# Performance work log

Measured on AMD Instinct MI355X. Metric: run time of the kernel, lower is better.

The kernel has to match this reference:

```python
import math
import jax, jax.numpy as jnp
from jax import lax
import numpy as np

D_MODEL = 1024
BATCH = 8
SEQ = 4096
DEPTH = 2
DEC_BATCH = 8
DEC_SEQ = 2048

GRID_W = 64
HEAD_DIM = 64
MIX_WIDTH = D_MODEL
Q_BLOCK = 128
NORM_EPS = 1e-6
A_HEADS = 4
A_KV_HEADS = 2
A_THETA = 10000.0
B_HEADS = 4
B_SUB = HEAD_DIM // 2
B_ROT = B_SUB // 4
PARTIAL_THETA = 500000.0
C_HEADS = 4
RET_THETA = 10000.0
RET_CHUNK = 128
D_HEADS = 4
W_LORA = 64
A_LORA = 64
G_LORA = 128
WKV_GN_EPS = 64e-5
D_FF = ((-(-8 * D_MODEL // 3) + 255) // 256) * 256

A_W = A_HEADS * HEAD_DIM
A_KV_W = A_KV_HEADS * HEAD_DIM
B_W = B_HEADS * HEAD_DIM
C_W = C_HEADS * HEAD_DIM
D_W = D_HEADS * HEAD_DIM
A_COLS = A_W + 2 * A_KV_W
B_COLS = 3 * B_W
C_COLS = 4 * C_W
D_SPLITS = (D_W, D_W, D_W, W_LORA, W_LORA, A_LORA, G_LORA)
D_COLS = 3 * D_W + 2 * W_LORA + A_LORA + G_LORA
IN_COLS = A_COLS + B_COLS + C_COLS + D_COLS
GROUP_OFFS = (A_COLS, A_COLS + B_COLS, A_COLS + B_COLS + C_COLS)


def _rms(x, gain, eps=NORM_EPS):
    xf = x.astype(jnp.float32)
    y = xf * lax.rsqrt(jnp.mean(xf * xf, axis=-1, keepdims=True) + eps)
    return (y * gain.astype(jnp.float32)).astype(x.dtype)


def _split(z, sizes):
    offs = [int(o) for o in np.cumsum(sizes)[:-1]]
    return jnp.split(z, offs, axis=-1)


def _angles(pos, rot_dim, theta):
    inv = theta ** (-jnp.arange(0, rot_dim, 2, dtype=jnp.float32) / rot_dim)
    return pos.astype(jnp.float32)[:, None] * inv[None, :]


def _rotate(x, ang):
    half = x.shape[-1] // 2
    x1, x2 = x[..., :half], x[..., half:]
    c = jnp.cos(ang)[None, :, None, :].astype(x.dtype)
    s = jnp.sin(ang)[None, :, None, :].astype(x.dtype)
    return jnp.concatenate([x1 * c - x2 * s, x2 * c + x1 * s], axis=-1)


def _mixer_gqa(z, q_gain, k_gain, row_idx, col_idx):
    bn, t, _ = z.shape
    q, k, v = _split(z, (A_W, A_KV_W, A_KV_W))
    q = _rms(q.reshape(bn, t, A_HEADS, HEAD_DIM), q_gain)
    k = _rms(k.reshape(bn, t, A_KV_HEADS, HEAD_DIM), k_gain)
    v = v.reshape(bn, t, A_KV_HEADS, HEAD_DIM)
    half = HEAD_DIM // 2
    ang_r = _angles(row_idx, half, A_THETA)
    ang_c = _angles(col_idx, half, A_THETA)

    def axial(x):
        return jnp.concatenate([_rotate(x[..., :half], ang_r), _rotate(x[..., half:], ang_c)], axis=-1)

    q, k = axial(q), axial(k)
    g = A_HEADS // A_KV_HEADS
    nb = t // Q_BLOCK
    qb = q.reshape(bn, nb, Q_BLOCK, A_KV_HEADS, g, HEAD_DIM).transpose(1, 0, 3, 4, 2, 5)
    kt = k.transpose(0, 2, 1, 3)
    vt = v.transpose(0, 2, 1, 3)
    scale = HEAD_DIM ** -0.5

    def block(qblk):
        s = jnp.einsum('bhgqd,bhkd->bhgqk', qblk, kt).astype(jnp.float32) * scale
        p = jax.nn.softmax(s, axis=-1).astype(vt.dtype)
        return jnp.einsum('bhgqk,bhkd->bhgqd', p, vt)

    o = lax.map(block, qb)
    return o.transpose(1, 0, 4, 2, 3, 5).reshape(bn, t, A_W)


def _mixer_diff(z, lam_params, subln_gain, pos, lam_init):
    bn, t, _ = z.shape
    q, k, v = _split(z, (B_W, B_W, B_W))
    q = q.reshape(bn, t, 2 * B_HEADS, B_SUB)
    k = k.reshape(bn, t, 2 * B_HEADS, B_SUB)
    v = v.reshape(bn, t, B_HEADS, HEAD_DIM)
    ang = _angles(pos, B_ROT, PARTIAL_THETA)

    def partial_rope(x):
        return jnp.concatenate([_rotate(x[..., :B_ROT], ang), x[..., B_ROT:]], axis=-1)

    q, k = partial_rope(q), partial_rope(k)
    lp = lam_params.astype(jnp.float32)
    lam = jnp.exp(jnp.sum(lp[0] * lp[1])) - jnp.exp(jnp.sum(lp[2] * lp[3])) + lam_init
    nb = t // Q_BLOCK
    qb = q.reshape(bn, nb, Q_BLOCK, 2 * B_HEADS, B_SUB).transpose(1, 0, 3, 2, 4)
    kt = k.transpose(0, 2, 1, 3)
    vt = v.transpose(0, 2, 1, 3)
    scale = B_SUB ** -0.5

    def block(qblk):
        s = jnp.einsum('bhqd,bhkd->bhqk', qblk, kt).astype(jnp.float32) * scale
        p = jax.nn.softmax(s, axis=-1)
        p = p.reshape(p.shape[0], B_HEADS, 2, p.shape[2], p.shape[3])
        a = p[:, :, 0] - lam * p[:, :, 1]
        return jnp.einsum('bhqk,bhkd->bhqd', a.astype(vt.dtype), vt)

    o = lax.map(block, qb)
    o = o.transpose(1, 0, 3, 2, 4).reshape(bn, t, B_HEADS, HEAD_DIM)
    o = _rms(o, subln_gain) * (1.0 - lam_init)
    return o.reshape(bn, t, B_W)


def _retention_dir(q, k, v, log_gamma):
    bn, h, t, d = q.shape
    c = RET_CHUNK
    n = t // c
    qc = q.reshape(bn, h, n, c, d)
    kc = k.reshape(bn, h, n, c, d)
    vc = v.reshape(bn, h, n, c, d)
    i = jnp.arange(c, dtype=jnp.float32)
    lg = log_gamma.astype(jnp.float32)[:, None]
    diff = i[:, None] - i[None, :]
    dmask = jnp.where(diff >= 0, jnp.exp(lg[:, :, None] * jnp.maximum(diff, 0.0)), 0.0)
    inner = jnp.einsum('bhnid,bhnjd->bhnij', qc, kc) * dmask[None, :, None].astype(q.dtype)
    o_inner = jnp.einsum('bhnij,bhnje->bhnie', inner, vc)
    k_dec = jnp.exp(lg * (c - 1 - i))
    kv = jnp.einsum('bhnjd,bhnje->bhnde', kc * k_dec[None, :, None, :, None].astype(q.dtype), vc)
    g_chunk = jnp.exp(log_gamma.astype(jnp.float32) * c)[None, :, None, None]

    def step(state, kv_c):
        return g_chunk * state + kv_c, state

    s0 = jnp.zeros((bn, h, d, d), jnp.float32)
    _, states = lax.scan(step, s0, kv.transpose(2, 0, 1, 3, 4).astype(jnp.float32))
    states = states.transpose(1, 2, 0, 3, 4).astype(q.dtype)
    q_dec = jnp.exp(lg * (i + 1.0))
    cross = jnp.einsum('bhnid,bhnde->bhnie', qc * q_dec[None, :, None, :, None].astype(q.dtype), states)
    return (o_inner + cross).reshape(bn, h, t, d)


def _mixer_retention(z, gn_gain, pos, lg_fwd, lg_bwd):
    bn, t, _ = z.shape
    q, k, v, g = _split(z, (C_W, C_W, C_W, C_W))
    ang = _angles(pos, HEAD_DIM, RET_THETA)
    q = _rotate(q.reshape(bn, t, C_HEADS, HEAD_DIM), ang).transpose(0, 2, 1, 3)
    k = (_rotate(k.reshape(bn, t, C_HEADS, HEAD_DIM), ang) * (HEAD_DIM ** -0.5)).transpose(0, 2, 1, 3)
    v = v.reshape(bn, t, C_HEADS, HEAD_DIM).transpose(0, 2, 1, 3)
    fwd = _retention_dir(q, k, v, lg_fwd)
    bwd = jnp.flip(_retention_dir(jnp.flip(q, 2), jnp.flip(k, 2), jnp.flip(v, 2), lg_bwd), 2)
    o = (fwd + bwd).transpose(0, 2, 1, 3)
    o = _rms(o, gn_gain.reshape(C_HEADS, HEAD_DIM))
    return o.reshape(bn, t, C_W) * jax.nn.silu(g)


def _wkv7(r, w, k, v, kk, b, reverse):
    bn, t, h, n = r.shape
    xs = (r.transpose(1, 0, 2, 3), w.transpose(1, 0, 2, 3), k.transpose(1, 0, 2, 3),
          v.transpose(1, 0, 2, 3), kk.transpose(1, 0, 2, 3), b.transpose(1, 0, 2, 3))

    def step(state, xs_t):
        r_t, w_t, k_t, v_t, kk_t, b_t = xs_t
        sa = jnp.einsum('bhvk,bhk->bhv', state, -kk_t)
        state = state * w_t[:, :, None, :] + sa[..., None] * b_t[:, :, None, :] + v_t[..., None] * k_t[:, :, None, :]
        return state, jnp.einsum('bhvk,bhk->bhv', state, r_t)

    _, y = lax.scan(step, jnp.zeros((bn, h, n, n), jnp.float32), xs, reverse=reverse)
    return y.transpose(1, 0, 2, 3)


def _mixer_rwkv7(z, mu_prev, mu_next, w0, w_up, a0, a_up, g_up, k_k, k_a, r_k, gn_w, gn_b):
    bn, t, _ = z.shape
    z_prev = jnp.pad(z[:, :-1], ((0, 0), (1, 0), (0, 0)))
    z_next = jnp.pad(z[:, 1:], ((0, 0), (0, 1), (0, 0)))
    u = z + mu_prev * (z_prev - z) + mu_next * (z_next - z)
    r, k, v, wdf, wdb, ad, gd = _split(u, D_SPLITS)
    f32 = jnp.float32

    def decay(wd, w0_d, w_up_d):
        w = -jax.nn.softplus(-(w0_d + jnp.tanh(wd) @ w_up_d).astype(f32)) - 0.5
        return jnp.exp(-jnp.exp(w)).reshape(bn, t, D_HEADS, HEAD_DIM)

    dec_f = decay(wdf, w0[0], w_up[0])
    dec_b = decay(wdb, w0[1], w_up[1])
    a = jax.nn.sigmoid((a0 + ad @ a_up).astype(f32)).reshape(bn, t, D_HEADS, HEAD_DIM)
    g = (jax.nn.sigmoid(gd) @ g_up).astype(f32)
    rh = r.astype(f32).reshape(bn, t, D_HEADS, HEAD_DIM)
    kh = k.astype(f32).reshape(bn, t, D_HEADS, HEAD_DIM)
    vh = v.astype(f32).reshape(bn, t, D_HEADS, HEAD_DIM)
    kk = kh * k_k.astype(f32).reshape(D_HEADS, HEAD_DIM)
    kk = kk / jnp.maximum(jnp.sqrt(jnp.sum(kk * kk, axis=-1, keepdims=True)), 1e-12)
    kh = kh * (1.0 + (a - 1.0) * k_a.astype(f32).reshape(D_HEADS, HEAD_DIM))
    b = kk * a
    y = _wkv7(rh, dec_f, kh, vh, kk, b, False) + _wkv7(rh, dec_b, kh, vh, kk, b, True)
    mean = jnp.mean(y, axis=-1, keepdims=True)
    var = jnp.mean((y - mean) ** 2, axis=-1, keepdims=True)
    yn = (y - mean) * lax.rsqrt(var + WKV_GN_EPS) * gn_w.astype(f32).reshape(D_HEADS, HEAD_DIM) \
        + gn_b.astype(f32).reshape(D_HEADS, HEAD_DIM)
    yn = yn + jnp.sum(rh * kh * r_k.astype(f32), axis=-1, keepdims=True) * vh
    return (yn.reshape(bn, t, D_W) * g).astype(z.dtype)


def _trunk(x, p):
    bn, t, _ = x.shape
    rows = t // GRID_W
    row_idx = jnp.repeat(jnp.arange(rows), GRID_W)
    col_idx = jnp.tile(jnp.arange(GRID_W), rows)
    pos = jnp.arange(t)
    lg_fwd = jnp.log1p(-jnp.exp2(-5.0 - jnp.arange(C_HEADS, dtype=jnp.float32)))
    lg_bwd = lg_fwd[::-1]
    for l in range(DEPTH):
        h = _rms(x, p['norm_mix_pre'][l])
        z = h @ p['w_in'][l]
        z_a, z_b, z_c, z_d = jnp.split(z, list(GROUP_OFFS), axis=-1)
        lam_init = 0.8 - 0.6 * math.exp(-0.3 * l)
        o_a = _mixer_gqa(z_a, p['a_q_gain'][l], p['a_k_gain'][l], row_idx, col_idx)
        o_b = _mixer_diff(z_b, p['b_lambda'][l], p['b_subln_gain'][l], pos, lam_init)
        o_c = _mixer_retention(z_c, p['c_gn_gain'][l], pos, lg_fwd, lg_bwd)
        o_d = _mixer_rwkv7(z_d, p['d_mu_prev'][l], p['d_mu_next'][l], p['d_w0'][l], p['d_w_up'][l],
                           p['d_a0'][l], p['d_a_up'][l], p['d_g_up'][l], p['d_k_k'][l], p['d_k_a'][l],
                           p['d_r_k'][l], p['d_gn_w'][l], p['d_gn_b'][l])
        mix = jnp.concatenate([o_a, o_b, o_c, o_d], axis=-1) @ p['w_out'][l]
        x = x + _rms(mix, p['norm_mix_post'][l])
        h = _rms(x, p['norm_ffn_pre'][l])
        f = (jax.nn.silu(h @ p['ffn_w_gate'][l]) * (h @ p['ffn_w_up'][l])) @ p['ffn_w_down'][l]
        x = x + _rms(f, p['norm_ffn_post'][l])
    return x


def setup_inputs(seed: int = 0) -> dict:
    key = jax.random.key(seed)
# ... rest of the reference not shown
```

## Files before the change

kernel.hip:

```cpp
#include <hip/hip_runtime.h>
#include <hip/hip_cooperative_groups.h>
#include <cstdio>
#include <cstdint>
namespace cg = cooperative_groups;

#define DI __device__ __forceinline__
typedef unsigned short bf16_t;
typedef short bf16x8 __attribute__((ext_vector_type(8)));
typedef float f32x2 __attribute__((ext_vector_type(2)));
typedef float f32x4 __attribute__((ext_vector_type(4)));
typedef float f32x16 __attribute__((ext_vector_type(16)));
typedef unsigned u32x2 __attribute__((ext_vector_type(2)));
typedef unsigned u32x4 __attribute__((ext_vector_type(4)));
typedef __bf16 bf16x2_t __attribute__((ext_vector_type(2)));

constexpr int M0 = 32768, MT = 49152, DM = 1024, NIN = 3392, NINP = 3456, DFF = 2816;
constexpr int A_Q = 0, A_K = 256, A_V = 384, B_Q = 512, B_K = 768, B_V = 1024, C_Q = 1280, C_K = 1536, C_V = 1792, C_G = 2048, D_0 = 2304;
constexpr int PITCH = 144;
constexpr size_t PLANE = (size_t)MT * 256;
constexpr int LDS_BYTES = 73728;
constexpr float LOG2E = 1.4426950408889634f;
constexpr float EPS = 1e-6f;

enum { I_XP = 0, I_XS, I_NMPRE, I_NMPOST, I_NFPRE, I_NFPOST, I_WIN, I_WOUT, I_AQG, I_AKG, I_BLAM, I_BSUB, I_CGN, I_DMUP, I_DMUN, I_DW0, I_DWUP,
       I_DA0, I_DAUP, I_DGUP, I_DKK, I_DKA, I_DRK, I_DGNW, I_DGNB, I_FG, I_FU, I_FD };

struct Params {
  const float* in[28];
  float* out;
  bf16_t* z;
  bf16_t* pl;
  bf16_t* wtin;
  bf16_t* wtout;
  f32x2* tabC;
  f32x2* tabB;
  f32x2* tabA;
  int* ctr;
};

DI int opaque(int x) { asm volatile("" : "+v"(x)); return x; }
DI int opaque_s(int x) { asm volatile("" : "+s"(x)); return x; }
DI float bf2f(bf16_t v) { return __uint_as_float(((unsigned)v) << 16); }
DI float bflo(unsigned w) { return __uint_as_float(w << 16); }
DI float bfhi(unsigned w) { return __uint_as_float(w & 0xffff0000u); }
DI unsigned pk(float lo, float hi) { f32x2 v = {lo, hi}; bf16x2_t b = __builtin_convertvector(v, bf16x2_t); return __builtin_bit_cast(unsigned, b); }
DI bf16_t f2bf(float x) { return (bf16_t)(pk(x, 0.f) & 0xffffu); }
DI float dppf(float x, const int ctrl) { return x; }
#define DPPF(x, ctrl) __int_as_float(__builtin_amdgcn_update_dpp(0, __float_as_int(x), (ctrl), 0xF, 0xF, true))
DI float wave_sum(float v) {
  v += DPPF(v, 0xB1);
  v += DPPF(v, 0x4E);
  v += DPPF(v, 0x141);
  v += DPPF(v, 0x140);
  const int vi = __float_as_int(v);
  return (__int_as_float(__builtin_amdgcn_readlane(vi, 0)) + __int_as_float(__builtin_amdgcn_readlane(vi, 16))) +
         (__int_as_float(__builtin_amdgcn_readlane(vi, 32)) + __int_as_float(__builtin_amdgcn_readlane(vi, 48)));
}
DI float dpp_xor1(float x) { return __int_as_float(__builtin_amdgcn_update_dpp(0, __float_as_int(x), 0xB1, 0xF, 0xF, true)); }
DI float dpp_xor2(float x) { return __int_as_float(__builtin_amdgcn_update_dpp(0, __float_as_int(x), 0x4E, 0xF, 0xF, true)); }
DI float dpp_hmir(float x) { return __int_as_float(__builtin_amdgcn_update_dpp(0, __float_as_int(x), 0x141, 0xF, 0xF, true)); }
DI float red8(float x) { x += dpp_xor1(x); x += dpp_xor2(x); x += dpp_hmir(x); return x; }
DI float fexp2(float x) { return __builtin_amdgcn_exp2f(x); }
DI void seq_info(int s, int& row0, int& T) { if (s < 8) { row0 = s * 4096; T = 4096; } else { row0 = M0 + (s - 8) * 2048; T = 2048; } }
DI void row_info(int r, int& t, int& T) { if (r < M0) { t = r & 4095; T = 4096; } else { t = (r - M0) & 2047; T = 2048; } }
#define MFMA32(a, b, c) __builtin_amdgcn_mfma_f32_32x32x16_bf16((a), (b), (c), 0, 0, 0)

DI void conv_T(char* lds, const float* __restrict__ W, int K, int N, bf16_t* __restrict__ Wt, int mode, int tile) {
  float* t = (float*)lds;
  const int tid0 = opaque(threadIdx.x);
  const int ntn = N >> 6, kt = tile / ntn, nt = tile - kt * ntn, k0 = kt << 6, n0 = nt << 6;
#pragma unroll 4
  for (int i = 0; i < 16; ++i) { const int idx = tid0 + 256 * i, k = idx >> 6, n = idx & 63; t[k * 65 + n] = W[(size_t)(k0 + k) * N + n0 + n]; }
  __syncthreads();
#pragma unroll 4
  for (int i = 0; i < 8; ++i) {
    const int idx = tid0 + 256 * i, n = idx >> 5, k = (idx & 31) * 2, j = n0 + n;
    const int rho = (mode == 0) ? j : ((j >> 6) * 128 + ((j >> 5) & 1) * 64 + (mode - 1) * 32 + (j & 31));
    *(unsigned*)(Wt + (size_t)rho * K + k0 + k) = pk(t[k * 65 + n], t[(k + 1) * 65 + n]);
  }
  __syncthreads();
}

DI void row_phase(const float* __restrict__ xin, float* __restrict__ xout, const bf16_t* addsrc, const float* __restrict__ gpost,
                  const float* __restrict__ gpre, bf16_t* hout, int lane_in) {
  const int lane = opaque(lane_in);
  f32x4 x[4];
#pragma unroll
  for (int i = 0; i < 4; ++i) x[i] = *(const f32x4*)(xin + i * 256 + lane * 4);
  if (addsrc) {
    f32x4 m[4]; float ss = 0.f;
#pragma unroll
    for (int i = 0; i < 4; ++i) { const u32x2 w = *(const u32x2*)(addsrc + i * 256 + lane * 4); m[i] = (f32x4){bflo(w.x), bfhi(w.x), bflo(w.y), bfhi(w.y)};
      ss += m[i][0] * m[i][0] + m[i][1] * m[i][1] + m[i][2] * m[i][2] + m[i][3] * m[i][3]; }
    ss = wave_sum(ss); const float rs = rsqrtf(ss * (1.0f / 1024.0f) + EPS);
#pragma unroll
    for (int i = 0; i < 4; ++i) { const f32x4 g = *(const f32x4*)(gpost + i * 256 + lane * 4); x[i] += m[i] * rs * g; }
  }
#pragma unroll
  for (int i = 0; i < 4; ++i) *(f32x4*)(xout + i * 256 + lane * 4) = x[i];
  if (gpre) {
    float ss = 0.f;
#pragma unroll
    for (int i = 0; i < 4; ++i) ss += x[i][0] * x[i][0] + x[i][1] * x[i][1] + x[i][2] * x[i][2] + x[i][3] * x[i][3];
    ss = wave_sum(ss); const float rs = rsqrtf(ss * (1.0f / 1024.0f) + EPS);
#pragma unroll
    for (int i = 0; i < 4; ++i) { const f32x4 g = *(const f32x4*)(gpre + i * 256 + lane * 4); const f32x4 hv = x[i] * rs * g;
      u32x2 w; w.x = pk(hv[0], hv[1]); w.y = pk(hv[2], hv[3]); *(u32x2*)(hout + i * 256 + lane * 4) = w; }
  }
}

DI void row_phase2(const float* __restrict__ xinA, const float* __restrict__ xinB, float* __restrict__ xoutA, float* __restrict__ xoutB, const bf16_t* addA, const bf16_t* addB,
                   const float* __restrict__ gpost, const float* __restrict__ gpre, bf16_t* houtA, bf16_t* houtB, int lane_in) {
  const int lane = opaque(lane_in);
  f32x4 x[2][4]; u32x2 aw[2][4];
#pragma unroll
  for (int i = 0; i < 4; ++i) { x[0][i] = *(const f32x4*)(xinA + i * 256 + lane * 4); x[1][i] = *(const f32x4*)(xinB + i * 256 + lane * 4); }
  if (addA) {
#pragma unroll
    for (int i = 0; i < 4; ++i) { aw[0][i] = *(const u32x2*)(addA + i * 256 + lane * 4); aw[1][i] = *(const u32x2*)(addB + i * 256 + lane * 4); }
#pragma unroll
    for (int r = 0; r < 2; ++r) {
      f32x4 m[4]; float ss = 0.f;
#pragma unroll
      for (int i = 0; i < 4; ++i) { const u32x2 w = aw[r][i]; m[i] = (f32x4){bflo(w.x), bfhi(w.x), bflo(w.y), bfhi(w.y)};
        ss += m[i][0] * m[i][0] + m[i][1] * m[i][1] + m[i][2] * m[i][2] + m[i][3] * m[i][3]; }
      ss = wave_sum(ss); const float rs = rsqrtf(ss * (1.0f / 1024.0f) + EPS);
#pragma unroll
      for (int i = 0; i < 4; ++i) { const f32x4 g = *(const f32x4*)(gpost + i * 256 + lane * 4); x[r][i] += m[i] * rs * g; }
    }
  }
#pragma unroll
  for (int i = 0; i < 4; ++i) { *(f32x4*)(xoutA + i * 256 + lane * 4) = x[0][i]; *(f32x4*)(xoutB + i * 256 + lane * 4) = x[1][i]; }
  if (gpre) {
#pragma unroll
    for (int r = 0; r < 2; ++r) {
      float ss = 0.f;
#pragma unroll
      for (int i = 0; i < 4; ++i) ss += x[r][i][0] * x[r][i][0] + x[r][i][1] * x[r][i][1] + x[r][i][2] * x[r][i][2] + x[r][i][3] * x[r][i][3];
      ss = wave_sum(ss); const float rs = rsqrtf(ss * (1.0f / 1024.0f) + EPS);
      bf16_t* ho = r == 0 ? houtA : houtB;
#pragma unroll
      for (int i = 0; i < 4; ++i) { const f32x4 g = *(const f32x4*)(gpre + i * 256 + lane * 4); const f32x4 hv = x[r][i] * rs * g;
        u32x2 w; w.x = pk(hv[0], hv[1]); w.y = pk(hv[2], hv[3]); *(u32x2*)(ho + i * 256 + lane * 4) = w; }
    }
  }
}

struct ASrc { const bf16_t* b0; const bf16_t* b1; const bf16_t* b2; const bf16_t* b3; int s0, s1, s2, s3; int shift; };

struct EpiStore { bf16_t* out; int ldc; int nmax;
  DI void operator()(const f32x16 (&acc)[2][2], int mb, int nb, int n0, int wc, int l31, int h) const {
#pragma unroll
    for (int mf = 0; mf < 2; ++mf) { bf16_t* rp = out + (size_t)(mb + mf * 32 + l31) * ldc;
#pragma unroll
      for (int nf = 0; nf < 2; ++nf) { if (nb + nf * 32 < nmax) {
#pragma unroll
        for (int g = 0; g < 4; ++g) { u32x2 v; v.x = pk(acc[mf][nf][4 * g], acc[mf][nf][4 * g + 1]); v.y = pk(acc[mf][nf][4 * g + 2], acc[mf][nf][4 * g + 3]);
          *(u32x2*)(rp + nb + nf * 32 + 8 * g + 4 * h) = v; } } } }
  } };
struct EpiSwiGLU { bf16_t* out;
  DI void operator()(const f32x16 (&acc)[2][2], int mb, int nb, int n0, int wc, int l31, int h) const {
    const int hc = (n0 >> 7) * 64 + wc * 32;
#pragma unroll
    for (int mf = 0; mf < 2; ++mf) { bf16_t* rp = out + (size_t)(mb + mf * 32 + l31) * DFF + hc;
#pragma unroll
      for (int g = 0; g < 4; ++g) { float r[4];
#pragma unroll
        for (int e = 0; e < 4; ++e) { const float gt = acc[mf][0][4 * g + e], up = acc[mf][1][4 * g + e]; r[e] = gt / (1.0f + __expf(-gt)) * up; }
        u32x2 v; v.x = pk(r[0], r[1]); v.y = pk(r[2], r[3]); *(u32x2*)(rp + 8 * g + 4 * h) = v; } }
  } };

struct EpiIn { bf16_t* z; char* lds; const float* qg; const float* kg; const f32x2* tabA; const f32x2* tabB; const f32x2* tabC;
  DI void operator()(f32x16 (&acc)[2][2], int mb, int nb, int n0, int wc, int l31, int h) const {
    if (nb >= NIN) return;
    const bool isv = (nb >= A_V && nb < B_Q) || (nb >= B_V && nb < C_Q) || (nb >= C_V && nb < C_G);
    if (isv) {
      const int wv = (threadIdx.x >> 6);
      bf16_t* img = (bf16_t*)(lds + 32768 + wv * 9216);
#pragma unroll
      for (int mf = 0; mf < 2; ++mf)
#pragma unroll
        for (int nf = 0; nf < 2; ++nf)
#pragma unroll
          for (int i = 0; i < 16; ++i) { const int d = nf * 32 + (i & 3) + 8 * (i >> 2) + 4 * h; img[d * 72 + mf * 32 + l31] = f2bf(acc[mf][nf][i]); }
      __builtin_amdgcn_s_waitcnt(0xc07f);
      const int ln = l31 + 32 * h;
#pragma unroll
      for (int i = 0; i < 8; ++i) { const int q = ln + 64 * i, d = q >> 3, c8 = q & 7;
        const u32x4 v = *(const u32x4*)(img + d * 72 + c8 * 8); *(u32x4*)(z + (size_t)(mb + d) * NIN + nb + c8 * 8) = v; }
      return;
    }
#pragma unroll
    for (int mf = 0; mf < 2; ++mf) {
      const int row = mb + mf * 32 + l31; int t, T; row_info(row, t, T);
      if (nb < A_V) {
        const bool isq = nb < A_K; const float* gn = isq ? qg : kg;
        float ss = 0.f;
#pragma unroll
        for (int nf = 0; nf < 2; ++nf)
#pragma unroll
          for (int i = 0; i < 16; ++i) ss += acc[mf][nf][i] * acc[mf][nf][i];
        ss += __shfl_xor(ss, 32);
        const float rs = rsqrtf(ss * (1.0f / 64.0f) + EPS) * (isq ? 0.125f * LOG2E : 1.0f);
#pragma unroll
        for (int nf = 0; nf < 2; ++nf) {
          const int pos = nf == 0 ? (t >> 6) : (t & 63);
#pragma unroll
          for (int g = 0; g < 4; ++g)
#pragma unroll
            for (int e = 0; e < 4; ++e) acc[mf][nf][4 * g + e] *= rs * gn[nf * 32 + 8 * g + 4 * h + e];
#pragma unroll
          for (int g = 0; g < 2; ++g)
#pragma unroll
            for (int e = 0; e < 4; ++e) { const f32x2 cs = tabA[pos * 16 + 8 * g + 4 * h + e];
              const float x1 = acc[mf][nf][4 * g + e], x2 = acc[mf][nf][4 * (g + 2) + e];
              acc[mf][nf][4 * g + e] = x1 * cs.x - x2 * cs.y; acc[mf][nf][4 * (g + 2) + e] = x2 * cs.x + x1 * cs.y; }
        }
      } else if (nb >= B_Q && nb < B_V) {
        const bool isq = nb < B_K;
#pragma unroll
        for (int nf = 0; nf < 2; ++nf) {
#pragma unroll
          for (int e = 0; e < 4; ++e) { const f32x2 cs = tabB[t * 4 + e]; const float v = acc[mf][nf][e]; const float o = __shfl_xor(v, 32);
            acc[mf][nf][e] = (h == 0) ? (v * cs.x - o * cs.y) : (v * cs.x + o * cs.y); }
          if (isq) {
#pragma unroll
            for (int i = 0; i < 16; ++i) acc[mf][nf][i] *= 0.17677669529663687f * LOG2E; }
        }
      } else if (nb >= C_Q && nb < C_V) {
        const float sc = nb < C_K ? 1.0f : 0.125f;
#pragma unroll
        for (int g = 0; g < 4; ++g)
#pragma unroll
          for (int e = 0; e < 4; ++e) { const f32x2 cs = tabC[t * 32 + 8 * g + 4 * h + e]; const float x1 = acc[mf][0][4 * g + e], x2 = acc[mf][1][4 * g + e];
            acc[mf][0][4 * g + e] = (x1 * cs.x - x2 * cs.y) * sc; acc[mf][1][4 * g + e] = (x2 * cs.x + x1 * cs.y) * sc; }
      }
      bf16_t* rp = z + (size_t)row * NIN + nb;
#pragma unroll
      for (int nf = 0; nf < 2; ++nf)
#pragma unroll
        for (int g = 0; g < 4; ++g) { u32x2 v; v.x = pk(acc[mf][nf][4 * g], acc[mf][nf][4 * g + 1]); v.y = pk(acc[mf][nf][4 * g + 2], acc[mf][nf][4 * g + 3]);
          *(u32x2*)(rp + nf * 32 + 8 * g + 4 * h) = v; }
    }
  } };

// ... 401 lines not shown
        for (int s2 = 0; s2 < 2; ++s2) { u32x4 u; u.x = pk(st[kf][8 * s2], st[kf][8 * s2 + 1]); u.y = pk(st[kf][8 * s2 + 2], st[kf][8 * s2 + 3]);
          u.z = pk(st[kf][8 * s2 + 4], st[kf][8 * s2 + 5]); u.w = pk(st[kf][8 * s2 + 6], st[kf][8 * s2 + 7]); pf[kf * 2 + s2] = __builtin_bit_cast(bf16x8, u); }
#pragma unroll
      for (int df = 0; df < 2; ++df)
#pragma unroll
        for (int ksx = 0; ksx < 4; ++ksx) { const bf16x8 vfr = *(const bf16x8*)(vs + (df * 32 + l31) * PITCH + ksx * 32 + h * 16); o[mp][df] = MFMA32(vfr, pf[ksx], o[mp][df]); }
    }
  };
  if constexpr (MODE == 1) {
    AT_GLOAD(0, 0); AT_LSTORE(0, 0); __syncthreads();
#pragma unroll 1
    for (int t = 0; t < nt; ++t) {
      if (t + 1 < nt) AT_GLOAD(t + 1, 0);
      const char* ks = lds + (t & 1) * 18432;
      body(ks, ks + 9216, t);
      if (t + 1 < nt) AT_LSTORE((t + 1) & 1, 0);
      __syncthreads();
    }
  } else {
    AT_GLOAD(0, 0); AT_GLOAD(1, 1); AT_LSTORE(0, 0); __syncthreads();
#pragma unroll 1
    for (int t2 = 0; t2 < nt; t2 += 2) {
      if (t2 + 2 < nt) AT_GLOAD(t2 + 2, 0);
      body(lds, lds + 9216, t2);
      AT_LSTORE(1, 1);
      __syncthreads();
      if (t2 + 3 < nt) AT_GLOAD(t2 + 3, 1);
      body(lds + 18432, lds + 18432 + 9216, t2 + 1);
      if (t2 + 2 < nt) AT_LSTORE(0, 0);
      __syncthreads();
    }
  }
#undef AT_GLOAD
#undef AT_LSTORE
  f32x16 r[2];
  if (MODE == 0) {
    const float l = l_run[0] + __shfl_xor(l_run[0], 32); const float inv = 1.0f / l;
#pragma unroll
    for (int df = 0; df < 2; ++df) r[df] = o[0][df] * inv;
  } else if (MODE == 1) {
    const float* lp = p.in[I_BLAM] + layer * 128;
    float s01 = 0.f, s23 = 0.f;
    for (int i = 0; i < 32; ++i) { s01 += lp[i] * lp[32 + i]; s23 += lp[64 + i] * lp[96 + i]; }
    const float lam_init = 0.8f - 0.6f * expf(-0.3f * (float)layer);
    const float lam = expf(s01) - expf(s23) + lam_init;
    const float l0 = l_run[0] + __shfl_xor(l_run[0], 32), l1 = l_run[NMAP - 1] + __shfl_xor(l_run[NMAP - 1], 32);
    const float i0 = 1.0f / l0, i1 = lam / l1;
    float ss = 0.f;
#pragma unroll
    for (int df = 0; df < 2; ++df) { r[df] = o[0][df] * i0 - o[NMAP - 1][df] * i1;
#pragma unroll
      for (int i = 0; i < 16; ++i) ss += r[df][i] * r[df][i]; }
    ss += __shfl_xor(ss, 32);
    const float rs = rsqrtf(ss * (1.0f / 64.0f) + EPS) * (1.0f - lam_init);
    const float* sg = p.in[I_BSUB] + layer * 64;
#pragma unroll
    for (int df = 0; df < 2; ++df)
#pragma unroll
      for (int i = 0; i < 16; ++i) r[df][i] *= rs * sg[df * 32 + (i & 3) + 8 * (i >> 2) + 4 * h];
  } else {
    float ss = 0.f;
#pragma unroll
    for (int df = 0; df < 2; ++df)
#pragma unroll
      for (int i = 0; i < 16; ++i) ss += o[0][df][i] * o[0][df][i];
    ss += __shfl_xor(ss, 32);
    const float rs = rsqrtf(ss * (1.0f / 64.0f) + EPS);
    const float* gg = p.in[I_CGN] + layer * 256 + head * 64;
    const bf16_t* zg = p.z + (size_t)(row0 + qi) * NIN + C_G + head * 64;
#pragma unroll
    for (int df = 0; df < 2; ++df)
#pragma unroll
      for (int g = 0; g < 4; ++g) { const u32x2 gw = *(const u32x2*)(zg + df * 32 + 8 * g + 4 * h);
        const float gv[4] = {bflo(gw.x), bfhi(gw.x), bflo(gw.y), bfhi(gw.y)};
#pragma unroll
        for (int e = 0; e < 4; ++e) { const float x = gv[e]; r[df][4 * g + e] = o[0][df][4 * g + e] * rs * gg[df * 32 + 8 * g + 4 * h + e] * (x / (1.0f + __expf(-x))); } }
  }
#pragma unroll
  for (int df = 0; df < 2; ++df)
#pragma unroll
    for (int g = 0; g < 4; ++g) { u32x2 v; v.x = pk(r[df][4 * g], r[df][4 * g + 1]); v.y = pk(r[df][4 * g + 2], r[df][4 * g + 3]); *(u32x2*)(zq + df * 32 + 8 * g + 4 * h) = v; }
}

template <int MODE>
DI void attn3_item(char* lds, const Params& p, int layer, int seq, int head, int qt) {
  const int tid = opaque(threadIdx.x), lane = tid & 63, w = tid >> 6, l31 = lane & 31, h = lane >> 5;
  layer = opaque_s(layer); seq = opaque_s(seq); head = opaque_s(head); qt = opaque_s(qt);
  int row0, T; seq_info(seq, row0, T);
  const int QC = (MODE == 0 ? A_Q : C_Q) + head * 64;
  const int KC = MODE == 0 ? A_K + (head >> 1) * 64 : C_K + head * 64;
  const int VC = MODE == 0 ? A_V + (head >> 1) * 64 : C_V + head * 64;
  const int qw0 = qt * 256 + w * 64;
  bf16x8 qf[2][4];
#pragma unroll
  for (int qi = 0; qi < 2; ++qi)
#pragma unroll
    for (int s = 0; s < 4; ++s) qf[qi][s] = *(const bf16x8*)(p.z + (size_t)(row0 + qw0 + qi * 32 + l31) * NIN + QC + s * 16 + h * 8);
  const int srow = tid >> 3, sc8 = tid & 7;
  const bf16_t* kbase = p.z + (size_t)(row0 + srow) * NIN + KC + sc8 * 8;
  const bf16_t* vbase = p.z + (size_t)(row0 + srow) * NIN + VC + sc8 * 8;
  u32x4 rk[2], rv[2];
  const int nt = T >> 6;
  const int prow = (l31 & 19) | ((l31 & 4) << 1) | ((l31 & 8) >> 1);
#define A3_GLOAD(t) do { _Pragma("unroll") for (int i_ = 0; i_ < 2; ++i_) { const size_t off_ = (size_t)((t) * 64 + 32 * i_) * NIN; rk[i_] = *(const u32x4*)(kbase + off_); rv[i_] = *(const u32x4*)(vbase + off_); } } while (0)
#define A3_LSTORE(buf) do { char* ks_ = lds + (buf) * 18432; char* vs_ = ks_ + 9216; \
    _Pragma("unroll") for (int i_ = 0; i_ < 2; ++i_) { *(u32x4*)(ks_ + (srow + 32 * i_) * PITCH + sc8 * 16) = rk[i_]; *(u32x4*)(vs_ + (srow + 32 * i_) * PITCH + sc8 * 16) = rv[i_]; } } while (0)
  f32x16 o[2][2];
  float m_run[2], l_run[2];
#pragma unroll
  for (int a = 0; a < 2; ++a) { m_run[a] = -INFINITY; l_run[a] = 0.f;
#pragma unroll
    for (int b = 0; b < 2; ++b)
#pragma unroll
      for (int i = 0; i < 16; ++i) o[a][b][i] = 0.f; }
  float lf = 0.f, lb = 0.f;
  if (MODE == 2) { lf = log2f(1.0f - exp2f(-5.0f - (float)head)); lb = log2f(1.0f - exp2f(-5.0f - (float)(3 - head))); }
  A3_GLOAD(0); A3_LSTORE(0); __syncthreads();
#pragma unroll 1
  for (int t = 0; t < nt; ++t) {
    if (t + 1 < nt) A3_GLOAD(t + 1);
    const char* ks = lds + (t & 1) * 18432; const char* vs = ks + 9216;
    f32x16 st[2][2];
#pragma unroll
    for (int kf = 0; kf < 2; ++kf) {
#pragma unroll
      for (int qi = 0; qi < 2; ++qi)
#pragma unroll
        for (int i = 0; i < 16; ++i) st[qi][kf][i] = 0.f;
#pragma unroll
      for (int s = 0; s < 4; ++s) { const bf16x8 kfr = *(const bf16x8*)(ks + (kf * 32 + prow) * PITCH + s * 32 + h * 16);
#pragma unroll
        for (int qi = 0; qi < 2; ++qi) st[qi][kf] = MFMA32(kfr, qf[qi][s], st[qi][kf]); }
    }
    __builtin_amdgcn_sched_barrier(0);
#pragma unroll
    for (int qi = 0; qi < 2; ++qi) {
      bf16x8 pf[4];
      if (MODE == 2) {
        const int k0 = t * 64, qb = qw0 + qi * 32;
        const float dbase = (float)(qb + l31 - k0 - 8 * h);
        if (k0 + 63 < qb) {
#pragma unroll
          for (int kf = 0; kf < 2; ++kf)
#pragma unroll
            for (int i = 0; i < 16; ++i) { const float cc = (float)(32 * kf + (i & 3) + 4 * ((i >> 2) & 1) + 16 * ((i >> 3) & 1)); st[qi][kf][i] *= fexp2(lf * (dbase - cc)); }
        } else if (k0 > qb + 31) {
#pragma unroll
          for (int kf = 0; kf < 2; ++kf)
#pragma unroll
            for (int i = 0; i < 16; ++i) { const float cc = (float)(32 * kf + (i & 3) + 4 * ((i >> 2) & 1) + 16 * ((i >> 3) & 1)); st[qi][kf][i] *= fexp2(lb * (cc - dbase)); }
        } else {
#pragma unroll
          for (int kf = 0; kf < 2; ++kf)
#pragma unroll
            for (int i = 0; i < 16; ++i) { const float cc = (float)(32 * kf + (i & 3) + 4 * ((i >> 2) & 1) + 16 * ((i >> 3) & 1)); const float d = dbase - cc;
              float dd = fexp2(fminf(lf * d, -lb * d)); if (d == 0.f) dd = 2.0f; st[qi][kf][i] *= dd; }
        }
      } else {
        float mx = st[qi][0][0];
#pragma unroll
        for (int kf = 0; kf < 2; ++kf)
#pragma unroll
          for (int i = 0; i < 16; ++i) mx = fmaxf(mx, st[qi][kf][i]);
        mx = fmaxf(mx, __shfl_xor(mx, 32));
        const float mn = fmaxf(m_run[qi], mx); const float alpha = fexp2(m_run[qi] - mn); m_run[qi] = mn;
        float ps = 0.f;
#pragma unroll
        for (int kf = 0; kf < 2; ++kf)
#pragma unroll
          for (int i = 0; i < 16; ++i) { st[qi][kf][i] = fexp2(st[qi][kf][i] - mn); ps += st[qi][kf][i]; }
        l_run[qi] = l_run[qi] * alpha + ps;
#pragma unroll
        for (int df = 0; df < 2; ++df) o[qi][df] *= alpha;
      }
#pragma unroll
      for (int kf = 0; kf < 2; ++kf)
#pragma unroll
        for (int s2 = 0; s2 < 2; ++s2) { u32x4 u; u.x = pk(st[qi][kf][8 * s2], st[qi][kf][8 * s2 + 1]); u.y = pk(st[qi][kf][8 * s2 + 2], st[qi][kf][8 * s2 + 3]);
          u.z = pk(st[qi][kf][8 * s2 + 4], st[qi][kf][8 * s2 + 5]); u.w = pk(st[qi][kf][8 * s2 + 6], st[qi][kf][8 * s2 + 7]); pf[kf * 2 + s2] = __builtin_bit_cast(bf16x8, u); }
#pragma unroll
      for (int df = 0; df < 2; ++df)
#pragma unroll
        for (int ksx = 0; ksx < 4; ++ksx) { const bf16x8 vfr = *(const bf16x8*)(vs + (df * 32 + l31) * PITCH + ksx * 32 + h * 16); o[qi][df] = MFMA32(vfr, pf[ksx], o[qi][df]); }
      __builtin_amdgcn_sched_barrier(0);
    }
    __builtin_amdgcn_sched_barrier(0);
    if (t + 1 < nt) A3_LSTORE((t + 1) & 1);
    __syncthreads();
  }
#undef A3_GLOAD
#undef A3_LSTORE
#pragma unroll
  for (int qi = 0; qi < 2; ++qi) {
    const int qrow = row0 + qw0 + qi * 32 + l31;
    bf16_t* zq = p.z + (size_t)qrow * NIN + QC;
    f32x16 r[2];
    if (MODE == 0) {
      const float l = l_run[qi] + __shfl_xor(l_run[qi], 32); const float inv = 1.0f / l;
#pragma unroll
      for (int df = 0; df < 2; ++df) r[df] = o[qi][df] * inv;
    } else {
      float ss = 0.f;
#pragma unroll
      for (int df = 0; df < 2; ++df)
#pragma unroll
        for (int i = 0; i < 16; ++i) ss += o[qi][df][i] * o[qi][df][i];
      ss += __shfl_xor(ss, 32);
      const float rs = rsqrtf(ss * (1.0f / 64.0f) + EPS);
      const float* gg = p.in[I_CGN] + layer * 256 + head * 64;
      const bf16_t* zg = p.z + (size_t)qrow * NIN + C_G + head * 64;
#pragma unroll
      for (int df = 0; df < 2; ++df)
#pragma unroll
        for (int g = 0; g < 4; ++g) { const u32x2 gw = *(const u32x2*)(zg + df * 32 + 8 * g + 4 * h);
          const float gv[4] = {bflo(gw.x), bfhi(gw.x), bflo(gw.y), bfhi(gw.y)};
#pragma unroll
          for (int e = 0; e < 4; ++e) { const float x = gv[e]; r[df][4 * g + e] = o[qi][df][4 * g + e] * rs * gg[df * 32 + 8 * g + 4 * h + e] * (x / (1.0f + __expf(-x))); } }
    }
#pragma unroll
    for (int df = 0; df < 2; ++df)
#pragma unroll
      for (int g = 0; g < 4; ++g) { u32x2 v; v.x = pk(r[df][4 * g], r[df][4 * g + 1]); v.y = pk(r[df][4 * g + 2], r[df][4 * g + 3]); *(u32x2*)(zq + df * 32 + 8 * g + 4 * h) = v; }
  }
}

DI int next_item(int* ctr, int* sh) {
  __syncthreads();
  if (threadIdx.x == 0) *sh = atomicAdd(ctr, 1);
  __syncthreads();
  return *sh;
}

__global__ void __launch_bounds__(256, 2) fwd(Params p) {
  extern __shared__ __attribute__((aligned(16))) char lds[];
  __shared__ int s_item;
  cg::grid_group grid = cg::this_grid();
  const int bid = blockIdx.x, nb = gridDim.x, tid = threadIdx.x, lane = tid & 63, w = tid >> 6;
  if (bid == 0 && tid < 64) p.ctr[tid] = 0;
  for (int i = bid * 256 + tid; i < 4096 * 32; i += nb * 256) { const int t = i >> 5, j = i & 31; const float inv = powf(10000.0f, -(float)(2 * j) / 64.0f); float sn, cs; sincosf((float)t * inv, &sn, &cs); p.tabC[i] = (f32x2){cs, sn}; }
  for (int i = bid * 256 + tid; i < 4096 * 4; i += nb * 256) { const int t = i >> 2, j = i & 3; const float inv = powf(500000.0f, -(float)(2 * j) / 8.0f); float sn, cs; sincosf((float)t * inv, &sn, &cs); p.tabB[i] = (f32x2){cs, sn}; }
  for (int i = bid * 256 + tid; i < 64 * 16; i += nb * 256) { const int t = i >> 4, j = i & 15; const float inv = powf(10000.0f, -(float)(2 * j) / 32.0f); float sn, cs; sincosf((float)t * inv, &sn, &cs); p.tabA[i] = (f32x2){cs, sn}; }
  for (int l = 0; l < 2; ++l) {
    for (int i = bid * 256 + tid; i < 64 * 1024; i += nb * 256) p.wtin[(size_t)l * NINP * 1024 + (size_t)NIN * 1024 + i] = 0;
    for (int tl = bid; tl < 16 * 53; tl += nb) conv_T(lds, p.in[I_WIN] + (size_t)l * 1024 * NIN, 1024, NIN, p.wtin + (size_t)l * NINP * 1024, 0, tl);
    for (int tl = bid; tl < 16 * 16; tl += nb) conv_T(lds, p.in[I_WOUT] + (size_t)l * 1024 * 1024, 1024, 1024, p.wtout + (size_t)l * 1024 * 1024, 0, tl);
  }
  bf16_t* hb = p.pl;
  for (int row = bid * 4 + opaque(w); row < MT; row += nb * 4) {
    const float* xin = row < M0 ? p.in[I_XP] + (size_t)row * 1024 : p.in[I_XS] + (size_t)(row - M0) * 1024;
    row_phase(xin, p.out + (size_t)row * 1024, nullptr, nullptr, p.in[I_NMPRE], hb + (size_t)row * 1024, lane);
  }
  grid.sync();
  for (int l = 0; l < 2; ++l) {
    { ASrc A; A.b0 = hb; A.b1 = hb; A.b2 = hb; A.b3 = hb; A.s0 = A.s1 = A.s2 = A.s3 = 1024; A.shift = 12;
      EpiIn e; e.z = p.z; e.lds = lds; e.qg = p.in[I_AQG] + l * 64; e.kg = p.in[I_AKG] + l * 64; e.tabA = p.tabA; e.tabB = p.tabB; e.tabC = p.tabC;
      gemm_phase(lds, A, p.wtin + (size_t)l * NINP * 1024, 1024, 27, e); }
    grid.sync();
    for (int it = bid; it < MT / DTOK; it += nb) dprep_item(lds, p, l, it);
    grid.sync();
    for (;;) {
      const int it = next_item(p.ctr + l * 16, &s_item);
      if (it >= 256 + 2048 + 1024) break;
      if (it < 256) { const int i2 = it >> 1; const int sq = i2 < 64 ? (i2 >> 3) : 8 + ((i2 - 64) >> 3); rwkv_item(lds, p, sq, (i2 >> 1) & 3, i2 & 1, it & 1); }
      else {
        int j = it - 256;
        if (j < 2048) {
          if (j < 1024) attn_item<1>(lds, p, l, j >> 7, (j >> 5) & 3, j & 31);
          else { const int r = (j - 1024) & 511; if (j < 1536) attn3_item<2>(lds, p, l, r >> 6, (r >> 4) & 3, r & 15); else attn3_item<0>(lds, p, l, r >> 6, (r >> 4) & 3, r & 15); }
        } else { j -= 2048;
          if (j < 512) attn_item<1>(lds, p, l, 8 + (j >> 6), (j >> 4) & 3, j & 15);
          else { const int r = (j - 512) & 255; if (j < 768) attn3_item<2>(lds, p, l, 8 + (r >> 5), (r >> 3) & 3, r & 7); else attn3_item<0>(lds, p, l, 8 + (r >> 5), (r >> 3) & 3, r & 7); }
        }
      }
    }
    grid.sync();
    bf16_t* wtgu = p.pl + 5 * PLANE; bf16_t* wtd = wtgu + (size_t)2 * DFF * 1024;
    for (int it = bid; it < MT / DTOK + 3 * 704; it += nb) {
      if (it < MT / DTOK) dpost_item(lds, p, l, it);
      else { const int j = it - MT / DTOK;
        if (j < 704) conv_T(lds, p.in[I_FG] + (size_t)l * 1024 * DFF, 1024, DFF, wtgu, 1, j);
        else if (j < 1408) conv_T(lds, p.in[I_FU] + (size_t)l * 1024 * DFF, 1024, DFF, wtgu, 2, j - 704);
        else conv_T(lds, p.in[I_FD] + (size_t)l * DFF * 1024, DFF, 1024, wtd, 0, j - 1408); }
    }
    grid.sync();
    { ASrc A; A.b0 = p.z + A_Q; A.b1 = p.z + B_Q; A.b2 = p.z + C_Q; A.b3 = p.pl + 4 * PLANE; A.s0 = A.s1 = A.s2 = NIN; A.s3 = 256; A.shift = 8;
      EpiStore e; e.out = hb; e.ldc = 1024; e.nmax = 1024;
      gemm_phase(lds, A, p.wtout + (size_t)l * 1024 * 1024, 1024, 8, e); }
    grid.sync();
    for (int row = bid * 4 + opaque(w); row < MT; row += nb * 8) { const int rb = row + nb * 4;
      if (rb < MT) row_phase2(p.out + (size_t)row * 1024, p.out + (size_t)rb * 1024, p.out + (size_t)row * 1024, p.out + (size_t)rb * 1024, hb + (size_t)row * 1024, hb + (size_t)rb * 1024,
                              p.in[I_NMPOST] + l * 1024, p.in[I_NFPRE] + l * 1024, hb + (size_t)row * 1024, hb + (size_t)rb * 1024, lane);
      else row_phase(p.out + (size_t)row * 1024, p.out + (size_t)row * 1024, hb + (size_t)row * 1024, p.in[I_NMPOST] + l * 1024, p.in[I_NFPRE] + l * 1024, hb + (size_t)row * 1024, lane); }
    grid.sync();
    { ASrc A; A.b0 = hb; A.b1 = hb; A.b2 = hb; A.b3 = hb; A.s0 = A.s1 = A.s2 = A.s3 = 1024; A.shift = 12;
      EpiSwiGLU e; e.out = p.z;
      gemm_phase(lds, A, wtgu, 1024, 44, e); }
    grid.sync();
    { ASrc A; A.b0 = p.z; A.b1 = p.z; A.b2 = p.z; A.b3 = p.z; A.s0 = A.s1 = A.s2 = A.s3 = DFF; A.shift = 12;
      EpiStore e; e.out = hb; e.ldc = 1024; e.nmax = 1024;
      gemm_phase(lds, A, wtd, DFF, 8, e); }
    grid.sync();
    for (int row = bid * 4 + opaque(w); row < MT; row += nb * 8) { const int rb = row + nb * 4; const float* gp2 = l == 0 ? p.in[I_NMPRE] + 1024 : nullptr;
      if (rb < MT) row_phase2(p.out + (size_t)row * 1024, p.out + (size_t)rb * 1024, p.out + (size_t)row * 1024, p.out + (size_t)rb * 1024, hb + (size_t)row * 1024, hb + (size_t)rb * 1024,
                              p.in[I_NFPOST] + l * 1024, gp2, hb + (size_t)row * 1024, hb + (size_t)rb * 1024, lane);
      else row_phase(p.out + (size_t)row * 1024, p.out + (size_t)row * 1024, hb + (size_t)row * 1024, p.in[I_NFPOST] + l * 1024, gp2, hb + (size_t)row * 1024, lane); }
    if (l == 0) grid.sync();
  }
}

extern "C" void kernel_launch(void* const* d_in, const int* in_sizes, int n_in, void* d_out, int out_size,
                              void* d_ws, size_t ws_size, hipStream_t stream) {
  static int grid_blocks = 0;
  if (!grid_blocks) {
    int dev = 0, cus = 0, per_cu = 0;
    hipGetDevice(&dev);
    hipDeviceGetAttribute(&cus, hipDeviceAttributeMultiprocessorCount, dev);
    hipFuncSetAttribute((const void*)fwd, hipFuncAttributeMaxDynamicSharedMemorySize, LDS_BYTES);
    hipOccupancyMaxActiveBlocksPerMultiprocessor(&per_cu, fwd, 256, LDS_BYTES);
    if (per_cu > 2) per_cu = 2;
    if (per_cu < 1) per_cu = 1;
    grid_blocks = cus * per_cu;
  }
  Params p{};
  for (int i = 0; i < 28; ++i) p.in[i] = (const float*)d_in[i];
  p.out = (float*)d_out;
  char* ws = (char*)d_ws;
  size_t off = 0;
  p.z = (bf16_t*)(ws + off); off += (size_t)MT * NIN * 2;
  p.pl = (bf16_t*)(ws + off); off += 7 * PLANE * 2;
  p.wtin = (bf16_t*)(ws + off); off += (size_t)2 * NINP * 1024 * 2;
  p.wtout = (bf16_t*)(ws + off); off += (size_t)2 * 1024 * 1024 * 2;
  p.tabC = (f32x2*)(ws + off); off += (size_t)4096 * 32 * 8;
  p.tabB = (f32x2*)(ws + off); off += (size_t)4096 * 4 * 8;
  p.tabA = (f32x2*)(ws + off); off += (size_t)64 * 16 * 8;
  p.ctr = (int*)(ws + off); off += 256;
  if (off > ws_size) fprintf(stderr, "workspace too small: need %zu have %zu\n", off, ws_size);
  void* args[] = {&p};
  hipError_t e = hipLaunchCooperativeKernel((void*)fwd, dim3(grid_blocks), dim3(256), args, LDS_BYTES, stream);
  if (e != hipSuccess) fprintf(stderr, "coop launch failed: %s (grid %d)\n", hipGetErrorString(e), grid_blocks);
}
```

Before: 9.000 ms.

## Switch all GEMM phases to 128x256 tiles with XCD-aware tile scheduling

Result: no change. 8.954 ms (-0.5%).

```diff
diff --git a/kernel.hip b/kernel.hip
--- a/kernel.hip
+++ b/kernel.hip
@@ -14,7 +14,7 @@
 typedef unsigned u32x4 __attribute__((ext_vector_type(4)));
 typedef __bf16 bf16x2_t __attribute__((ext_vector_type(2)));
 
-constexpr int M0 = 32768, MT = 49152, DM = 1024, NIN = 3392, NINP = 3456, DFF = 2816;
+constexpr int M0 = 32768, MT = 49152, DM = 1024, NIN = 3392, NINP = 3584, DFF = 2816;
 constexpr int A_Q = 0, A_K = 256, A_V = 384, B_Q = 512, B_K = 768, B_V = 1024, C_Q = 1280, C_K = 1536, C_V = 1792, C_G = 2048, D_0 = 2304;
 constexpr int PITCH = 144;
 constexpr size_t PLANE = (size_t)MT * 256;
@@ -160,7 +160,7 @@
   } };
 struct EpiSwiGLU { bf16_t* out;
   DI void operator()(const f32x16 (&acc)[2][2], int mb, int nb, int n0, int wc, int l31, int h) const {
-    const int hc = (n0 >> 7) * 64 + wc * 32;
+    const int hc = (nb >> 6) * 32;
 #pragma unroll
     for (int mf = 0; mf < 2; ++mf) { bf16_t* rp = out + (size_t)(mb + mf * 32 + l31) * DFF + hc;
 #pragma unroll
@@ -728,6 +728,76 @@
     for (int g = 0; g < 4; ++g) { u32x2 v; v.x = pk(r[df][4 * g], r[df][4 * g + 1]); v.y = pk(r[df][4 * g + 2], r[df][4 * g + 3]); *(u32x2*)(zq + df * 32 + 8 * g + 4 * h) = v; }
 }
 
+template <class Epi>
+DI void gemm_tile2(char* lds, const ASrc& A, const bf16_t* __restrict__ Bt, int K, int m0, int n0, const Epi& epi) {
+  const int tid = opaque(threadIdx.x), lane = tid & 63, w = __builtin_amdgcn_readfirstlane(tid >> 6), wr = w >> 1, wc = w & 1, l31 = lane & 31, h = lane >> 5;
+  const int nk = K >> 5, smask = (1 << A.shift) - 1;
+  LASP char* ldsl = (LASP char*)lds;
+  f32x16 acc[2][4];
+#pragma unroll
+  for (int a = 0; a < 2; ++a)
+#pragma unroll
+    for (int b = 0; b < 4; ++b)
+#pragma unroll
+      for (int i = 0; i < 16; ++i) acc[a][b][i] = 0.f;
+  const int lrow = lane >> 2, lslot = lane & 3;
+  int goffA[2], goffB[4];
+#pragma unroll
+  for (int i = 0; i < 2; ++i) { const int r = (2 * w + i) * 16 + lrow, c = lslot ^ ((r >> 2) & 3); goffA[i] = (r << 2) | c; }
+#pragma unroll
+  for (int i = 0; i < 4; ++i) { const int r = (4 * w + i) * 16 + lrow, c = lslot ^ ((r >> 2) & 3); goffB[i] = r * K + c * 8; }
+#define G2_ISSUE(kt, st) do { const int k0_ = (kt) << 5, seg_ = k0_ >> A.shift, kk_ = k0_ & smask; \
+    const bf16_t* bp_ = seg_ == 0 ? A.b0 : seg_ == 1 ? A.b1 : seg_ == 2 ? A.b2 : A.b3; const int st_ = seg_ == 0 ? A.s0 : seg_ == 1 ? A.s1 : seg_ == 2 ? A.s2 : A.s3; \
+    _Pragma("unroll") for (int i_ = 0; i_ < 2; ++i_) { \
+      const bf16_t* ga_ = bp_ + (size_t)(m0 + (goffA[i_] >> 2)) * st_ + kk_ + (goffA[i_] & 3) * 8; \
+      __builtin_amdgcn_global_load_lds((const unsigned*)ga_, (LASP unsigned*)(ldsl + (st) * 24576 + (2 * w + i_) * 1024), 16, 0, 0); } \
+    _Pragma("unroll") for (int i_ = 0; i_ < 4; ++i_) { \
+      const bf16_t* gb_ = Bt + (size_t)n0 * K + goffB[i_] + k0_; \
+      __builtin_amdgcn_global_load_lds((const unsigned*)gb_, (LASP unsigned*)(ldsl + (st) * 24576 + 8192 + (4 * w + i_) * 1024), 16, 0, 0); } } while (0)
+  const int xr = (l31 >> 2) & 3;
+  int coff[2];
+#pragma unroll
+  for (int s = 0; s < 2; ++s) coff[s] = ((2 * s + h) ^ xr) * 16;
+#define G2_COMPUTE(st) do { const char* as = lds + (st) * 24576; const char* bs = as + 8192; \
+    bf16x8 af[2][2], wf[2][4]; \
+    _Pragma("unroll") for (int s = 0; s < 2; ++s) { \
+      _Pragma("unroll") for (int mf = 0; mf < 2; ++mf) af[s][mf] = *(const bf16x8*)(as + (wr * 64 + mf * 32 + l31) * 64 + coff[s]); \
+      _Pragma("unroll") for (int nf = 0; nf < 4; ++nf) wf[s][nf] = *(const bf16x8*)(bs + (wc * 128 + nf * 32 + l31) * 64 + coff[s]); } \
+    __builtin_amdgcn_sched_barrier(0); __builtin_amdgcn_s_setprio(1); \
+    _Pragma("unroll") for (int s = 0; s < 2; ++s) \
+      _Pragma("unroll") for (int mf = 0; mf < 2; ++mf) _Pragma("unroll") for (int nf = 0; nf < 4; ++nf) acc[mf][nf] = MFMA32(wf[s][nf], af[s][mf], acc[mf][nf]); \
+    __builtin_amdgcn_s_setprio(0); __builtin_amdgcn_sched_barrier(0); } while (0)
+  G2_ISSUE(0, 0);
+  for (int kt = 0; kt < nk; kt += 2) {
+    asm volatile("s_waitcnt vmcnt(0)" ::: "memory"); __syncthreads();
+    G2_ISSUE(kt + 1, 1);
+    G2_COMPUTE(0);
+    asm volatile("s_waitcnt vmcnt(0)" ::: "memory"); __syncthreads();
+    if (kt + 2 < nk) G2_ISSUE(kt + 2, 0);
+    G2_COMPUTE(1);
+  }
+  __syncthreads();
+#pragma unroll
+  for (int hf = 0; hf < 2; ++hf) {
+    f32x16 t[2][2];
+#pragma unroll
+    for (int mf = 0; mf < 2; ++mf) { t[mf][0] = acc[mf][2 * hf]; t[mf][1] = acc[mf][2 * hf + 1]; }
+    epi(t, m0 + wr * 64, n0 + wc * 128 + hf * 64, n0, wc, l31, h);
+  }
+  __syncthreads();
+#undef G2_ISSUE
+#undef G2_COMPUTE
+}
+
+template <class Epi>
+DI void gemm_phase2(char* lds, const ASrc& A, const bf16_t* Bt, int K, int ntn, const Epi& epi) {
+  const int xcd = blockIdx.x & 7, j = blockIdx.x >> 3, nloc = gridDim.x >> 3, per = 48 * ntn, grp = 8 * ntn;
+  for (int li = j; li < per; li += nloc) {
+    const int sg = li / grp, wi = li - sg * grp, nt = wi >> 3, mt = xcd * 48 + sg * 8 + (wi & 7);
+    gemm_tile2(lds, A, Bt, K, mt * 128, nt * 256, epi);
+  }
+}
+
 template <int MODE>
 DI void attn3_item(char* lds, const Params& p, int layer, int seq, int head, int qt) {
   const int tid = opaque(threadIdx.x), lane = tid & 63, w = tid >> 6, l31 = lane & 31, h = lane >> 5;
@@ -887,7 +957,7 @@
   for (int i = bid * 256 + tid; i < 4096 * 4; i += nb * 256) { const int t = i >> 2, j = i & 3; const float inv = powf(500000.0f, -(float)(2 * j) / 8.0f); float sn, cs; sincosf((float)t * inv, &sn, &cs); p.tabB[i] = (f32x2){cs, sn}; }
   for (int i = bid * 256 + tid; i < 64 * 16; i += nb * 256) { const int t = i >> 4, j = i & 15; const float inv = powf(10000.0f, -(float)(2 * j) / 32.0f); float sn, cs; sincosf((float)t * inv, &sn, &cs); p.tabA[i] = (f32x2){cs, sn}; }
   for (int l = 0; l < 2; ++l) {
-    for (int i = bid * 256 + tid; i < 64 * 1024; i += nb * 256) p.wtin[(size_t)l * NINP * 1024 + (size_t)NIN * 1024 + i] = 0;
+    for (int i = bid * 256 + tid; i < (NINP - NIN) * 1024; i += nb * 256) p.wtin[(size_t)l * NINP * 1024 + (size_t)NIN * 1024 + i] = 0;
     for (int tl = bid; tl < 16 * 53; tl += nb) conv_T(lds, p.in[I_WIN] + (size_t)l * 1024 * NIN, 1024, NIN, p.wtin + (size_t)l * NINP * 1024, 0, tl);
     for (int tl = bid; tl < 16 * 16; tl += nb) conv_T(lds, p.in[I_WOUT] + (size_t)l * 1024 * 1024, 1024, 1024, p.wtout + (size_t)l * 1024 * 1024, 0, tl);
   }
@@ -900,7 +970,7 @@
   for (int l = 0; l < 2; ++l) {
     { ASrc A; A.b0 = hb; A.b1 = hb; A.b2 = hb; A.b3 = hb; A.s0 = A.s1 = A.s2 = A.s3 = 1024; A.shift = 12;
       EpiIn e; e.z = p.z; e.lds = lds; e.qg = p.in[I_AQG] + l * 64; e.kg = p.in[I_AKG] + l * 64; e.tabA = p.tabA; e.tabB = p.tabB; e.tabC = p.tabC;
-      gemm_phase(lds, A, p.wtin + (size_t)l * NINP * 1024, 1024, 27, e); }
+      gemm_phase2(lds, A, p.wtin + (size_t)l * NINP * 1024, 1024, 14, e); }
     grid.sync();
     for (int it = bid; it < MT / DTOK; it += nb) dprep_item(lds, p, l, it);
     grid.sync();
@@ -931,7 +1001,7 @@
     grid.sync();
     { ASrc A; A.b0 = p.z + A_Q; A.b1 = p.z + B_Q; A.b2 = p.z + C_Q; A.b3 = p.pl + 4 * PLANE; A.s0 = A.s1 = A.s2 = NIN; A.s3 = 256; A.shift = 8;
       EpiStore e; e.out = hb; e.ldc = 1024; e.nmax = 1024;
-      gemm_phase(lds, A, p.wtout + (size_t)l * 1024 * 1024, 1024, 8, e); }
+      gemm_phase2(lds, A, p.wtout + (size_t)l * 1024 * 1024, 1024, 4, e); }
     grid.sync();
     for (int row = bid * 4 + opaque(w); row < MT; row += nb * 8) { const int rb = row + nb * 4;
       if (rb < MT) row_phase2(p.out + (size_t)row * 1024, p.out + (size_t)rb * 1024, p.out + (size_t)row * 1024, p.out + (size_t)rb * 1024, hb + (size_t)row * 1024, hb + (size_t)rb * 1024,
@@ -940,11 +1010,11 @@
     grid.sync();
     { ASrc A; A.b0 = hb; A.b1 = hb; A.b2 = hb; A.b3 = hb; A.s0 = A.s1 = A.s2 = A.s3 = 1024; A.shift = 12;
       EpiSwiGLU e; e.out = p.z;
-      gemm_phase(lds, A, wtgu, 1024, 44, e); }
+      gemm_phase2(lds, A, wtgu, 1024, 22, e); }
     grid.sync();
     { ASrc A; A.b0 = p.z; A.b1 = p.z; A.b2 = p.z; A.b3 = p.z; A.s0 = A.s1 = A.s2 = A.s3 = DFF; A.shift = 12;
       EpiStore e; e.out = hb; e.ldc = 1024; e.nmax = 1024;
-      gemm_phase(lds, A, wtd, DFF, 8, e); }
+      gemm_phase2(lds, A, wtd, DFF, 4, e); }
     grid.sync();
     for (int row = bid * 4 + opaque(w); row < MT; row += nb * 8) { const int rb = row + nb * 4; const float* gp2 = l == 0 ? p.in[I_NMPRE] + 1024 : nullptr;
       if (rb < MT) row_phase2(p.out + (size_t)row * 1024, p.out + (size_t)rb * 1024, p.out + (size_t)row * 1024, p.out + (size_t)rb * 1024, hb + (size_t)row * 1024, hb + (size_t)rb * 1024,
```
